# Kernel tuning notes

Measured on AMD Instinct MI355X. Metric: run time of the kernel, lower is better.

The kernel has to match this reference:

```python
import jax, jax.numpy as jnp
from jax import lax
import numpy as np

D_MODEL = 1024
BATCH = 4
SEQ = 8192
DEPTH = 2

N_A = DEPTH // 2
N_B = DEPTH - N_A
MEM_LEN = 256
MEM_HEADS = 4
MEM_DH = D_MODEL // (2 * MEM_HEADS)
MEM_WIDTH = MEM_HEADS * MEM_DH
GLA_HEADS = 4
GLA_DV = D_MODEL // (2 * GLA_HEADS)
GLA_DK = GLA_DV // 2
GLA_QK = GLA_HEADS * GLA_DK
GLA_V = GLA_HEADS * GLA_DV
GLA_RANK = 16
GLA_TAU = 16.0
GLA_CHUNK = 64
NSA_HEADS = 8
NSA_GROUPS = 2
NSA_HPG = NSA_HEADS // NSA_GROUPS
NSA_DH = D_MODEL // (2 * NSA_HEADS)
NSA_WIDTH = NSA_HEADS * NSA_DH
KV_WIDTH = NSA_GROUPS * NSA_DH
CMP_BLOCK = 32
CMP_STRIDE = 16
CMP_HIDDEN = 256
SEL_BLOCK = 64
SEL_TOPN = 16
WINDOW = 512
Q_BLOCK = 128
FFN_DIM = ((8 * D_MODEL // 3 + 127) // 128) * 128
CONV_WIDTH = 3
EPS = 1e-6
A_PROJ = 2 * GLA_QK + 2 * GLA_V + GLA_RANK + MEM_WIDTH
B_PROJ = NSA_WIDTH + 3 * NSA_HEADS + MEM_WIDTH
SHARED_KV_PROJ = 6 * KV_WIDTH


F32 = jnp.float32


def rmsnorm(x, g):
    xf = x.astype(F32)
    y = xf * lax.rsqrt(jnp.mean(xf * xf, axis=-1, keepdims=True) + EPS)
    return y.astype(x.dtype) * g


def split_cols(z, widths):
    idx = [int(i) for i in np.cumsum(widths)[:-1]]
    return jnp.split(z, idx, axis=-1)


def masked_softmax(s, mask):
    s = jnp.where(mask, s.astype(F32), -jnp.inf)
    m = jnp.max(s, axis=-1, keepdims=True)
    m = jnp.where(jnp.isfinite(m), m, 0.0)
    e = jnp.exp(s - m)
    return e / jnp.maximum(jnp.sum(e, axis=-1, keepdims=True), 1e-30)


def alibi_slopes(n):
    return jnp.exp2(-8.0 * jnp.arange(1, n + 1, dtype=F32) / n)


def mem_attend(mq, mem_k, mem_v):
    B, T, _ = mq.shape
    qh = mq.reshape(B, T, MEM_HEADS, MEM_DH) * (MEM_DH ** -0.5)
    s = jnp.einsum('bthd,bmhd->bhtm', qh, mem_k)
    p = jax.nn.softmax(s.astype(F32), axis=-1).astype(mem_v.dtype)
    return jnp.einsum('bhtm,bmhd->bthd', p, mem_v).reshape(B, T, MEM_WIDTH)


def gla_chunked(q, k, v, log_a):
    B, T, H, DK = q.shape
    DV = v.shape[-1]
    C = GLA_CHUNK
    NC = T // C

    def chunks(a):
        return a.astype(F32).reshape(B, NC, C, H, a.shape[-1]).transpose(1, 0, 3, 2, 4)

    causal = jnp.tril(jnp.ones((C, C), dtype=bool))[:, :, None]

    def step(S, inp):
        qc, kc, vc, gc = inp
        b = jnp.cumsum(gc, axis=2)
        b_last = b[:, :, -1:, :]
        o_inter = jnp.einsum('bhtd,bhde->bhte', qc * jnp.exp(b), S)
        decay = jnp.exp(jnp.where(causal, b[:, :, :, None, :] - b[:, :, None, :, :], -jnp.inf))
        attn = jnp.einsum('bhtd,bhsd,bhtsd->bhts', qc, kc, decay)
        o = o_inter + jnp.einsum('bhts,bhse->bhte', attn, vc)
        S = jnp.exp(b_last[:, :, 0, :])[..., None] * S + jnp.einsum('bhsd,bhse->bhde', kc * jnp.exp(b_last - b), vc)
        return S, o

    S0 = jnp.zeros((B, H, DK, DV), F32)
    _, o = lax.scan(step, S0, (chunks(q), chunks(k), chunks(v), chunks(log_a)))
    return o.transpose(1, 0, 3, 2, 4).reshape(B, T, H, DV)


def gla_layer_mix(h, mem_k, mem_v, w_in, w_alpha, b_alpha, g_head, w_out):
    B, T, _ = h.shape
    q, k, v, r, alr, mq = split_cols(h @ w_in, [GLA_QK, GLA_QK, GLA_V, GLA_V, GLA_RANK, MEM_WIDTH])
    q = q.reshape(B, T, GLA_HEADS, GLA_DK) * (GLA_DK ** -0.5)
    k = k.reshape(B, T, GLA_HEADS, GLA_DK)
    v = v.reshape(B, T, GLA_HEADS, GLA_DV)
    log_a = jax.nn.log_sigmoid((alr @ w_alpha + b_alpha).astype(F32)) / GLA_TAU
    log_a = log_a.reshape(B, T, GLA_HEADS, GLA_DK)
    o = gla_chunked(q, k, v, log_a).astype(h.dtype)
    o = rmsnorm(o, g_head).reshape(B, T, GLA_V) * jax.nn.silu(r)
    m = mem_attend(mq, mem_k, mem_v)
    return jnp.concatenate([o, m], axis=-1) @ w_out


def compress_blocks(a, pe, w1, w2):
    B, T, G, DH = a.shape
    n_sub = CMP_BLOCK // CMP_STRIDE
    sub = a.reshape(B, T // CMP_STRIDE, CMP_STRIDE, G, DH)
    ncmp = T // CMP_STRIDE - n_sub + 1
    blocks = jnp.concatenate([sub[:, i:i + ncmp] for i in range(n_sub)], axis=2)
    blocks = blocks + pe[:, None, :]
    flat = blocks.transpose(0, 1, 3, 2, 4).reshape(B, ncmp, G, CMP_BLOCK * DH)
    return jax.nn.gelu(flat @ w1) @ w2


def nsa_shared_kv(x, g_kv, w_kv, pe_k, pe_v, w_ck1, w_ck2, w_cv1, w_cv2):
    B, T, _ = x.shape
    kv = (rmsnorm(x, g_kv) @ w_kv).reshape(B, T, 6, NSA_GROUPS, NSA_DH)
    k_c, v_c, k_s, v_s, k_w, v_w = [kv[:, :, i] for i in range(6)]
    return (compress_blocks(k_c, pe_k, w_ck1, w_ck2), compress_blocks(v_c, pe_v, w_cv1, w_cv2),
            k_s, v_s, k_w, v_w)


def selection_overlap(ncmp, ns):
    cs = jnp.arange(ncmp) * CMP_STRIDE
    ss = jnp.arange(ns) * SEL_BLOCK
    ov = jnp.minimum(cs[:, None] + CMP_BLOCK, ss[None, :] + SEL_BLOCK) - jnp.maximum(cs[:, None], ss[None, :])
    return jnp.clip(ov, 0, None).astype(F32) / CMP_BLOCK


def nsa_attend(q, gates, k_cmp, v_cmp, k_slc, v_slc, k_win, v_win):
    B, T, H, DH = q.shape
    G, HPG = NSA_GROUPS, NSA_HPG
    nqb = T // Q_BLOCK
    ncmp = k_cmp.shape[1]
    ns = T // SEL_BLOCK
    n_sel = min(SEL_TOPN, ns)
    slope = alibi_slopes(H).reshape(G, HPG)[None, None, :, :, None]
    cmp_end = jnp.arange(ncmp) * CMP_STRIDE + CMP_BLOCK - 1
    overlap = selection_overlap(ncmp, ns)

    def to_blocks(a):
        return a.reshape(B, ns, SEL_BLOCK, G, DH).transpose(0, 3, 1, 2, 4)

    ks_b, vs_b = to_blocks(k_slc), to_blocks(v_slc)
    pad = ((0, 0), (WINDOW, 0), (0, 0), (0, 0))
    kw_pad, vw_pad = jnp.pad(k_win, pad), jnp.pad(v_win, pad)
    gather = jax.vmap(jax.vmap(lambda blocks, ix: blocks[ix]))
    sel_off = jnp.arange(SEL_BLOCK)
    win_off = jnp.arange(Q_BLOCK + WINDOW)
    blk = jnp.arange(ns)

    def one_block(inp):
        qi, gi, bi = inp
        t = bi * Q_BLOCK + jnp.arange(Q_BLOCK)
        dist_c = (t[:, None] - cmp_end[None, :])
        s = jnp.einsum('bqghd,bngd->bqghn', qi, k_cmp).astype(F32) - slope * dist_c.astype(F32)[None, :, None, None, :]
        p_c = masked_softmax(s, (dist_c >= 0)[None, :, None, None, :])
        o_c = jnp.einsum('bqghn,bngd->bqghd', p_c.astype(v_cmp.dtype), v_cmp)
        cur = t // SEL_BLOCK
        imp = jnp.einsum('bqghn,nj->bqgj', p_c, overlap)
        valid = (blk[None, :] <= cur[:, None])[None, :, None, :]
        forced = ((blk[None, :] == 0) | (blk[None, :] == cur[:, None]) | (blk[None, :] == cur[:, None] - 1))[None, :, None, :]
        imp = jnp.where(forced, jnp.inf, jnp.where(valid, imp, -jnp.inf))
        _, idx = lax.top_k(imp, n_sel)
        idx = idx.transpose(0, 2, 1, 3)
        kg = gather(ks_b, idx).reshape(B, G, Q_BLOCK, n_sel * SEL_BLOCK, DH)
        vg = gather(vs_b, idx).reshape(B, G, Q_BLOCK, n_sel * SEL_BLOCK, DH)
        pos = (idx[..., None] * SEL_BLOCK + sel_off).reshape(B, G, Q_BLOCK, n_sel * SEL_BLOCK)
        dist_s = (t[None, None, :, None] - pos).transpose(0, 2, 1, 3)[:, :, :, None, :]
        s = jnp.einsum('bqghd,bgqsd->bqghs', qi, kg).astype(F32) - slope * dist_s.astype(F32)
        p_s = masked_softmax(s, dist_s >= 0)
        o_s = jnp.einsum('bqghs,bgqsd->bqghd', p_s.astype(vg.dtype), vg)
        start = bi * Q_BLOCK
        kw = lax.dynamic_slice_in_dim(kw_pad, start, Q_BLOCK + WINDOW, axis=1)
        vw = lax.dynamic_slice_in_dim(vw_pad, start, Q_BLOCK + WINDOW, axis=1)
        kpos = start - WINDOW + win_off
        dist_w = t[:, None] - kpos[None, :]
        mask_w = ((dist_w >= 0) & (dist_w < WINDOW) & (kpos >= 0)[None, :])[None, :, None, None, :]
        s = jnp.einsum('bqghd,bkgd->bqghk', qi, kw).astype(F32) - slope * dist_w.astype(F32)[None, :, None, None, :]
        p_w = masked_softmax(s, mask_w)
        o_w = jnp.einsum('bqghk,bkgd->bqghd', p_w.astype(vw.dtype), vw)
        return gi[..., 0:1] * o_c + gi[..., 1:2] * o_s + gi[..., 2:3] * o_w

    qb = q.reshape(B, nqb, Q_BLOCK, G, HPG, DH).transpose(1, 0, 2, 3, 4, 5)
    gb = gates.reshape(B, nqb, Q_BLOCK, G, HPG, 3).transpose(1, 0, 2, 3, 4, 5).astype(q.dtype)
    out = lax.map(one_block, (qb, gb, jnp.arange(nqb)))
    return out.transpose(1, 0, 2, 3, 4, 5).reshape(B, T, H * DH)


def nsa_layer_mix(h, shared, mem_k, mem_v, w_in, w_out):
    B, T, _ = h.shape
    q, gl, mq = split_cols(h @ w_in, [NSA_WIDTH, 3 * NSA_HEADS, MEM_WIDTH])
    q = q.reshape(B, T, NSA_HEADS, NSA_DH) * (NSA_DH ** -0.5)
    gates = jax.nn.sigmoid(gl.reshape(B, T, NSA_HEADS, 3))
    o = nsa_attend(q, gates, *shared)
    m = mem_attend(mq, mem_k, mem_v)
    return jnp.concatenate([o, m], axis=-1) @ w_out


def conv_ffn(h, w_up, conv_w, conv_b, w_down):
    T = h.shape[1]
    a, b = jnp.split(h @ w_up, 2, axis=-1)
    a_pad = jnp.pad(a, ((0, 0), (CONV_WIDTH - 1, 0), (0, 0)))
    a = sum(a_pad[:, j:j + T] * conv_w[j] for j in range(CONV_WIDTH)) + conv_b
    return (jax.nn.silu(a) * b) @ w_down


def setup_inputs(seed: int = 0) -> dict:
    key = jax.random.key(seed)
    ks = jax.random.split(key, 26)

    def nrm(k, shape, scale):
        return jax.random.normal(k, shape, F32) * scale

    def gain(k, shape):
        return 1.0 + 0.02 * jax.random.normal(k, shape, F32)

    D = D_MODEL
    return {
        'x': nrm(ks[0], (BATCH, SEQ, D), 1.0),
        'mem': nrm(ks[1], (BATCH, MEM_LEN, D), 1.0),
        'g_mix': gain(ks[2], (DEPTH, D)),
        'g_ffn': gain(ks[3], (DEPTH, D)),
        'g_mem': gain(ks[4], (DEPTH, D)),
        'w_mem_kv': nrm(ks[5], (DEPTH, D, 2 * MEM_WIDTH), D ** -0.5),
        'w_up': nrm(ks[6], (DEPTH, D, 2 * FFN_DIM), D ** -0.5),
        'conv_w': nrm(ks[7], (DEPTH, CONV_WIDTH, FFN_DIM), CONV_WIDTH ** -0.5),
        'conv_b': nrm(ks[8], (DEPTH, FFN_DIM), 0.01),
        'w_down': nrm(ks[9], (DEPTH, FFN_DIM, D), FFN_DIM ** -0.5),
        'a_w_in': nrm(ks[10], (N_A, D, A_PROJ), D ** -0.5),
        'a_w_alpha': nrm(ks[11], (N_A, GLA_RANK, GLA_QK), GLA_RANK ** -0.5),
        'a_b_alpha': nrm(ks[12], (N_A, GLA_QK), 0.01),
        'a_g_head': gain(ks[13], (N_A, GLA_DV)),
        'a_w_out': nrm(ks[14], (N_A, GLA_V + MEM_WIDTH, D), (GLA_V + MEM_WIDTH) ** -0.5),
        'g_kv': gain(ks[15], (D,)),
# ... rest of the reference not shown
```

## Files before the change

kernel.hip:

```cpp
#include <hip/hip_runtime.h>
#include <cstdio>
#include <cstdint>
namespace pg8 {
#define PG8_LAS __attribute__((address_space(3)))
typedef unsigned short bf16_t;
typedef short bf16x8 __attribute__((ext_vector_type(8)));
typedef float f32x4 __attribute__((ext_vector_type(4)));
typedef unsigned u32x4 __attribute__((ext_vector_type(4)));
typedef unsigned u32x2 __attribute__((ext_vector_type(2)));
constexpr int BM = 256, BK = 64, HALF = 128, HTB = HALF * BK * 2  , STAGE_BYTES = 8 * HTB, NXCD = 8, WGM = 8;

__host__ __device__ __forceinline__ int lds_byte(int r, int c) { const int st = (r >> 4) * 2 + (c >> 5), rr = r & 15, cc = c & 31, ob = rr * 64 + cc * 2; return st * 1024 + (ob ^ (((ob >> 9) & 1) << 5)); }
__host__ __device__ __forceinline__ void stage_rc(int b, int& R, int& C) { const int st = b / 1024, sb = b % 1024, swz = sb ^ (((sb >> 9) & 1) << 5); R = (st >> 1) * 16 + swz / 64; C = (st & 1) * 32 + (swz % 64) / 2; }
__host__ __device__ __forceinline__ int perm32(int rho) { const int n = rho >> 4, i = rho & 15; return 8 * (i >> 2) + 4 * n + (i & 3); }

struct Unit { int pm, pn; };
struct Gemm { const bf16_t* A; const bf16_t* Bt; int M, N, K, lda; };

struct StaticOrder {
    int nM, nN, nwg, G, c;
    __host__ __device__ void init(int M, int N, int G_, int c_) { nM = M / BM; nN = N / BM; nwg = nM * nN; G = G_; c = c_; }
    __host__ __device__ bool next(int i, Unit& u) const {
        const long L = (long)i * G + c; if (L >= nwg) return false;
        int wgid = (int)L; { const int q = nwg / NXCD, r = nwg % NXCD, xcd = wgid % NXCD, off = wgid / NXCD; wgid = (xcd < r ? xcd * (q + 1) : r * (q + 1) + (xcd - r) * q) + off; }
// ... 840 lines not shown
        LAS float* Ltot = (LAS float*)(lds + NS_MAIN) + tid;
        const bf16* kcb = KCMP + (size_t)(bg * NCMPP) * 64; const bf16* vcb = KCMP + (size_t)(4096 + bg * NCMPP) * 64;
        const int nt = (4 * qt + 3 + 63) >> 6;
        float m = 0.f, l = 0.f;
#pragma unroll 1
        for (int st = 0; 2 * st < nt; ++st) {
            NSA_STAGE_BAR();
            { const int i2 = 2 * st + 2, sb = ((sp + st + 1) & 1) * 2; if (i2 < nt) { nsa_dma(kcb, nullptr, (nt - 1 - i2) * 64, lds, sb, wave, lane); if (i2 + 1 < nt) nsa_dma(kcb, nullptr, (nt - 2 - i2) * 64, lds, sb + 1, wave, lane); }
              else { nsa_dma(kcb, vcb, (nt - 1) * 64, lds, sb, wave, lane); if (nt > 1) nsa_dma(kcb, vcb, (nt - 2) * 64, lds, sb + 1, wave, lane); } }
#pragma unroll 1
            for (int h2 = 0; h2 < 2; ++h2) { const int it = 2 * st + h2; if (it >= nt) break; const int kt = nt - 1 - it, buf = ((sp + st) & 1) * 2 + h2;
                const int base = t - 31 - 16 * (64 * kt + 4 * hi);
                f32x16 p0, p1; nsa_bias<16>(p0, p1, base, slope2, m); qkt<4>(p0, p1, lds + NS_K + buf * 8192, qr, r32, hi);
                if (1024 * kt + 1039 > tmin) nsa_mask<16, false>(p0, p1, base);
                nsa_softmax<0>(p0, p1, m, l, nullptr); }
        }
        sp = (sp + ((nt + 1) >> 1)) & 1;
        l += __shfl_xor(l, 32);
        const float invl = 1.0f / fmaxf(l, 1e-30f);
        f32x16 o[2]; o[0] = (f32x16){}; o[1] = (f32x16){};
        const bf16* ksb = KVC + 2 * KVSTRIDE + (size_t)bg * 8192 * 64; const bf16* vsb = KVC + 3 * KVSTRIDE + (size_t)bg * 8192 * 64;
#pragma unroll 1
        for (int st = 0; 2 * st < nt; ++st) {
            NSA_STAGE_BAR();
            { const int i2 = 2 * st + 2, sb = ((sp + st + 1) & 1) * 2; if (i2 < nt) { nsa_dma(kcb, vcb, (nt - 1 - i2) * 64, lds, sb, wave, lane); if (i2 + 1 < nt) nsa_dma(kcb, vcb, (nt - 2 - i2) * 64, lds, sb + 1, wave, lane); }
              else { nsa_dma(ksb, vsb, cur * 64, lds, sb, wave, lane); if (cur > 0) nsa_dma(ksb, vsb, (cur - 1) * 64, lds, sb + 1, wave, lane); } }
#pragma unroll 1
            for (int h2 = 0; h2 < 2; ++h2) { const int it = 2 * st + h2; if (it >= nt) break; const int kt = nt - 1 - it, buf = ((sp + st) & 1) * 2 + h2;
                const int base = t - 31 - 16 * (64 * kt + 4 * hi);
                f32x16 p0, p1; nsa_bias<16>(p0, p1, base, slope2, m); qkt<4>(p0, p1, lds + NS_K + buf * 8192, qr, r32, hi);
                s16x4 vl[2][4], vh[2][4]; vfrag_issue<2>(vl, vh, lds + NS_V + buf * 8192, lane);
                if (1024 * kt + 1039 > tmin) nsa_mask<16, false>(p0, p1, base);
#pragma unroll
                for (int r = 0; r < 16; ++r) { p0[r] = __builtin_amdgcn_exp2f(p0[r]) * invl; p1[r] = __builtin_amdgcn_exp2f(p1[r]) * invl; }
#pragma unroll
                for (int pi = 0; pi < 2; ++pi)
#pragma unroll
                    for (int rg = 0; rg < 4; ++rg) { const f32x16& pp = pi ? p1 : p0; float v3 = 0.5f * pp[4 * rg + 3]; float vm = (pp[4 * rg] + pp[4 * rg + 1]) + (pp[4 * rg + 2] + v3);
                        vm += dpp_xor1(vm); vm += dpp_xor2(vm); v3 += dpp_xor1(v3); v3 += dpp_xor2(v3);
                        const int a = 16 * kt + 8 * pi + 2 * rg + hi;
                        if (hp == 0) { Lmain[ql * NS_PITCH + a] = vm; Lspill[ql * NS_PITCH + a] = v3; } }
                bf16x8 pa[4]; pack_p(pa, p0, p1);
                pv_frag<2>(o, vl, vh, pa); }
        }
        sp = (sp + ((nt + 1) >> 1)) & 1;
        __syncthreads();
#pragma unroll
        for (int db = 0; db < 2; ++db)
#pragma unroll
            for (int r = 0; r < 16; ++r) o[db][r] *= gate[0];
        {
            int q = tid >> 3, s8 = tid & 7; asm volatile("" : "+v"(q), "+v"(s8));
            unsigned mw0 = 0u, mw1 = 0u, mw2 = 0u, mw3 = 0u;
            if (cur < 16) { mw0 = (1u << (cur + 1)) - 1u; }
            else {
                float val[16];
#pragma unroll
                for (int k = 0; k < 16; ++k) { const int j = s8 + 8 * k;
                    val[k] = (j > cur) ? -INFINITY : ((j == 0 || j >= cur - 1) ? INFINITY : Lmain[q * NS_PITCH + j] + Lspill[q * NS_PITCH + j - 1]); }
#pragma unroll 1
                for (int round = 0; round < 16; ++round) {
                    float bv = val[0]; int bj = s8;
#pragma unroll
                    for (int k = 1; k < 16; ++k) { const bool gt = val[k] > bv; bv = gt ? val[k] : bv; bj = gt ? (s8 + 8 * k) : bj; }
#pragma unroll
                    for (int stp = 0; stp < 3; ++stp) {
                        const float ov = __int_as_float(stp == 0 ? __builtin_amdgcn_mov_dpp(__float_as_int(bv), 0xB1, 0xf, 0xf, true) : stp == 1 ? __builtin_amdgcn_mov_dpp(__float_as_int(bv), 0x4E, 0xf, 0xf, true) : __builtin_amdgcn_mov_dpp(__float_as_int(bv), 0x141, 0xf, 0xf, true));
                        const int oj = stp == 0 ? __builtin_amdgcn_mov_dpp(bj, 0xB1, 0xf, 0xf, true) : stp == 1 ? __builtin_amdgcn_mov_dpp(bj, 0x4E, 0xf, 0xf, true) : __builtin_amdgcn_mov_dpp(bj, 0x141, 0xf, 0xf, true);
                        const bool tk = (ov > bv) || (ov == bv && oj < bj); bv = tk ? ov : bv; bj = tk ? oj : bj; }
#pragma unroll
                    for (int k = 0; k < 16; ++k) val[k] = (bj == s8 + 8 * k) ? -INFINITY : val[k];
                    const unsigned bit = 1u << (bj & 31); const int wsel = bj >> 5;
                    mw0 |= (wsel == 0) ? bit : 0u; mw1 |= (wsel == 1) ? bit : 0u; mw2 |= (wsel == 2) ? bit : 0u; mw3 |= (wsel == 3) ? bit : 0u;
                }
            }
            if (s8 == 0) { Lmask[q * 4 + 0] = mw0; Lmask[q * 4 + 1] = mw1; Lmask[q * 4 + 2] = mw2; Lmask[q * 4 + 3] = mw3;
                atomicOr((unsigned*)&Lunion[0], mw0); atomicOr((unsigned*)&Lunion[1], mw1); atomicOr((unsigned*)&Lunion[2], mw2); atomicOr((unsigned*)&Lunion[3], mw3); }
        }
        __syncthreads();
        int nsel;
        { const unsigned u0 = Lunion[0], u1 = Lunion[1], u2 = Lunion[2], u3 = Lunion[3];
          nsel = __builtin_amdgcn_readfirstlane(__popc(u0) + __popc(u1) + __popc(u2) + __popc(u3));
          if (tid < 128) { const unsigned uw = (tid < 32) ? u0 : (tid < 64) ? u1 : (tid < 96) ? u2 : u3; const int bp = tid & 31;
              if ((uw >> bp) & 1u) { int pos = __popc(uw & ((1u << bp) - 1u)); if (tid >= 32) pos += __popc(u0); if (tid >= 64) pos += __popc(u1); if (tid >= 96) pos += __popc(u2); Lblist[pos] = tid; } } }
        const unsigned mq0 = Lmask[ql * 4 + 0], mq1 = Lmask[ql * 4 + 1], mq2 = Lmask[ql * 4 + 2], mq3 = Lmask[ql * 4 + 3];
        __syncthreads();
#pragma unroll
        for (int db = 0; db < 2; ++db)
#pragma unroll
            for (int r = 0; r < 16; ++r) Ltot[(db * 16 + r) * 512] = o[db][r];
        const bf16* kwb = KVC + 4 * KVSTRIDE + (size_t)bg * 8192 * 64; const bf16* vwb = KVC + 5 * KVSTRIDE + (size_t)bg * 8192 * 64;
        o[0] = (f32x16){}; o[1] = (f32x16){}; m = 0.f; l = 0.f;
#pragma unroll 1
        for (int st = 0; 2 * st < nsel; ++st) {
            NSA_STAGE_BAR();
            { const int i2 = 2 * st + 2, sb = ((sp + st + 1) & 1) * 2; if (i2 < nsel) { nsa_dma(ksb, vsb, __builtin_amdgcn_readfirstlane(Lblist[nsel - 1 - i2]) * 64, lds, sb, wave, lane); if (i2 + 1 < nsel) nsa_dma(ksb, vsb, __builtin_amdgcn_readfirstlane(Lblist[nsel - 2 - i2]) * 64, lds, sb + 1, wave, lane); }
              else { nsa_dma(kwb, vwb, qt * 64, lds, sb, wave, lane); if (qt > 0) nsa_dma(kwb, vwb, (qt - 1) * 64, lds, sb + 1, wave, lane); } }
#pragma unroll 1
            for (int h2 = 0; h2 < 2; ++h2) { const int i = 2 * st + h2; if (i >= nsel) break; const int j = __builtin_amdgcn_readfirstlane(Lblist[nsel - 1 - i]), buf = ((sp + st) & 1) * 2 + h2;
                const unsigned wj = (j < 32) ? mq0 : (j < 64) ? mq1 : (j < 96) ? mq2 : mq3; const bool selq = (wj >> (j & 31)) & 1u;
                const int base = t - (64 * j + 4 * hi);
                f32x16 p0, p1; nsa_bias<1>(p0, p1, base, slope2, m, selq);
                qkt<4>(p0, p1, lds + NS_K + buf * 8192, qr, r32, hi);
                s16x4 vl[2][4], vh[2][4]; vfrag_issue<2>(vl, vh, lds + NS_V + buf * 8192, lane);
                if (j == cur) nsa_mask<1, false>(p0, p1, base);
                nsa_softmax<2>(p0, p1, m, l, o);
                bf16x8 pa[4]; pack_p(pa, p0, p1);
                pv_frag<2>(o, vl, vh, pa); }
        }
        sp = (sp + ((nsel + 1) >> 1)) & 1;
        { l += __shfl_xor(l, 32); const float sc = gate[1] / fmaxf(l, 1e-30f);
#pragma unroll
          for (int db = 0; db < 2; ++db)
#pragma unroll
            for (int r = 0; r < 16; ++r) Ltot[(db * 16 + r) * 512] += sc * o[db][r]; }
        o[0] = (f32x16){}; o[1] = (f32x16){}; m = 0.f; l = 0.f;
        const int j0 = qt >= 8 ? qt - 8 : 0, nw = qt - j0 + 1;
#pragma unroll 1
        for (int st = 0; 2 * st < nw; ++st) {
            NSA_STAGE_BAR();
            if (st == 0 && ok_n) { const size_t rown_ = (size_t)(bgn >> 1) * T + qtn * 64 + ql; const int headn_ = (bgn & 1) * 4 + hp;
#pragma unroll
                for (int d0 = 0; d0 < 4; ++d0) qnx[d0] = *(const bf16x8*)(PB + rown_ * NPB + PB_Q + headn_ * 64 + d0 * 16 + hi * 8);
#pragma unroll
                for (int i = 0; i < 3; ++i) gnx[i] = PB[rown_ * NPB + PB_GL + headn_ * 3 + i]; }
            { const int i2 = 2 * st + 2, sb = ((sp + st + 1) & 1) * 2; if (i2 < nw) { nsa_dma(kwb, vwb, (qt - i2) * 64, lds, sb, wave, lane); if (i2 + 1 < nw) nsa_dma(kwb, vwb, (qt - i2 - 1) * 64, lds, sb + 1, wave, lane); }
              else if (ok_n) { const int ntn = (4 * qtn + 3 + 63) >> 6; const bf16* kcn = KCMP + (size_t)(bgn * NCMPP) * 64; nsa_dma(kcn, nullptr, (ntn - 1) * 64, lds, sb, wave, lane); if (ntn > 1) nsa_dma(kcn, nullptr, (ntn - 2) * 64, lds, sb + 1, wave, lane); } }
#pragma unroll 1
            for (int h2 = 0; h2 < 2; ++h2) { const int i = 2 * st + h2; if (i >= nw) break; const int j = qt - i, buf = ((sp + st) & 1) * 2 + h2;
                const int base = t - (64 * j + 4 * hi);
                f32x16 p0, p1; nsa_bias<1>(p0, p1, base, slope2, m); qkt<4>(p0, p1, lds + NS_K + buf * 8192, qr, r32, hi);
                s16x4 vl[2][4], vh[2][4]; vfrag_issue<2>(vl, vh, lds + NS_V + buf * 8192, lane);
                if (j == qt || j + 8 == qt) nsa_mask<1, true>(p0, p1, base);
                nsa_softmax<2>(p0, p1, m, l, o);
                bf16x8 pa[4]; pack_p(pa, p0, p1);
                pv_frag<2>(o, vl, vh, pa); }
        }
        sp = (sp + ((nw + 1) >> 1)) & 1;
        { l += __shfl_xor(l, 32); const float sc = gate[2] / fmaxf(l, 1e-30f);
          bf16* op = CAT + row * 1024 + head * 64;
#pragma unroll
          for (int db = 0; db < 2; ++db)
#pragma unroll
            for (int rg = 0; rg < 4; rg += 2) { v2u wp[2];
#pragma unroll
                for (int k = 0; k < 2; ++k) { const int r_ = 4 * (rg + k); const float v0 = Ltot[(db * 16 + r_) * 512] + sc * o[db][r_], v1 = Ltot[(db * 16 + r_ + 1) * 512] + sc * o[db][r_ + 1], v2 = Ltot[(db * 16 + r_ + 2) * 512] + sc * o[db][r_ + 2], v3 = Ltot[(db * 16 + r_ + 3) * 512] + sc * o[db][r_ + 3];
                    wp[k].x = cvtpk(v0, v1); wp[k].y = cvtpk(v2, v3); }
                st_pair16(op + 32 * db + 8 * rg, hi, wp[0], wp[1]); } }
    }
#undef NSA_UNIT
    __builtin_amdgcn_s_setprio(0);
    asm volatile("s_waitcnt vmcnt(0)" ::: "memory"); __syncthreads();
}
constexpr size_t WS_DS = WS_OG, WS_SP = WS_LA, WS_DEC = WS_R2 + 96 * MiB, WS_BC = WS_BND;
constexpr int GL_ALR = 0, GL_TOT = 4096  , GL_KE = 8192, GL_V = 40960;
static_assert(GL_V + 65536 <= LDSCTL_OFF, "GLA LDS map");
__device__ __forceinline__ void gla_dma_v(const bf16* PA, int row0, LAS unsigned char* lds, int wave, int lane) {
#pragma unroll
    for (int j = 0; j < 8; ++j) { const int pc = wave * 8 + j, h = pc >> 4, db = (pc >> 2) & 3, kg4 = pc & 3;
        dma16((const char*)(PA + (size_t)(row0 + kg4 * 16 + (lane >> 2)) * NPA + PA_V + h * 128 + db * 32) + (lane & 3) * 16, lds + GL_V + h * 16384 + db * 4096 + kg4 * 1024); }
}
__device__ __forceinline__ void ph_gla_local(Frame& F) {
    const bf16* PA = WSP(bf16, WS_R1); float* BC = WSP(float, WS_BC); bf16* DS = WSP(bf16, WS_DS); float* DEC = WSP(float, WS_DEC);
    const float* wa = in_ptr(I_AWALPHA); const float* ba = in_ptr(I_ABALPHA);
    const int lane = F.lane, wave = F.wave, tid = F.tid, r32 = lane & 31, hi = lane >> 5;
    LAS unsigned char* lds = F.lds; LAS float* Lalr = (LAS float*)(lds + GL_ALR); LAS float* Ltot = (LAS float*)(lds + GL_TOT);
    typedef float f32x2_ __attribute__((ext_vector_type(2)));
    const int cp = tid & 127, qtr = tid >> 7, ch = 2 * cp, h = ch >> 6, d = ch & 63;
    float w0[16], w1[16];
#pragma unroll
    for (int j = 0; j < 16; ++j) { const f32x2_ t_ = *(const f32x2_*)(wa + j * 256 + ch); w0[j] = t_.x; w1[j] = t_.y; }
    const f32x2_ bias2 = *(const f32x2_*)(ba + ch);
#pragma unroll 1
    for (int u = blockIdx.x; u < 512; u += F.G) {
        const int b = u >> 7, c = u & 127, row0 = b * T + c * 64;
        gla_dma_v(PA, row0, lds, wave, lane);
#pragma unroll
        for (int k = 0; k < 2; ++k) { const int idx = tid + 512 * k; Lalr[idx] = bf2f(PA[(size_t)(row0 + (idx >> 4)) * NPA + PA_ALR + (idx & 15)]); }
        unsigned kraw[16];
#pragma unroll
        for (int i = 0; i < 16; ++i) kraw[i] = *(const unsigned*)(PA + (size_t)(row0 + qtr * 16 + i) * NPA + PA_K + ch);
        LDS_WAIT(); __syncthreads();
        float b0[16], b1[16]; float run0 = 0.f, run1 = 0.f;
#pragma unroll
        for (int i = 0; i < 16; ++i) { const LAS f32x4* ap = (const LAS f32x4*)(Lalr + (qtr * 16 + i) * 16); const f32x4 a0 = ap[0], a1 = ap[1], a2 = ap[2], a3 = ap[3];
            const float z0 = bias2.x + a0.x * w0[0] + a0.y * w0[1] + a0.z * w0[2] + a0.w * w0[3] + a1.x * w0[4] + a1.y * w0[5] + a1.z * w0[6] + a1.w * w0[7] + a2.x * w0[8] + a2.y * w0[9] + a2.z * w0[10] + a2.w * w0[11] + a3.x * w0[12] + a3.y * w0[13] + a3.z * w0[14] + a3.w * w0[15];
            const float z1 = bias2.y + a0.x * w1[0] + a0.y * w1[1] + a0.z * w1[2] + a0.w * w1[3] + a1.x * w1[4] + a1.y * w1[5] + a1.z * w1[6] + a1.w * w1[7] + a2.x * w1[8] + a2.y * w1[9] + a2.z * w1[10] + a2.w * w1[11] + a3.x * w1[12] + a3.y * w1[13] + a3.z * w1[14] + a3.w * w1[15];
            const float ls0 = fminf(z0, 0.f) - __logf(1.0f + __expf(-fabsf(z0))), ls1 = fminf(z1, 0.f) - __logf(1.0f + __expf(-fabsf(z1)));
            run0 += ls0 * (1.0f / 16.0f); b0[i] = run0; run1 += ls1 * (1.0f / 16.0f); b1[i] = run1; }
        { f32x2_ t_; t_.x = run0; t_.y = run1; ((LAS f32x2_*)Ltot)[qtr * 128 + cp] = t_; }
        LDS_WAIT(); __syncthreads();
        float bl0, bl1;
        { const f32x2_ t0 = ((const LAS f32x2_*)Ltot)[cp], t1 = ((const LAS f32x2_*)Ltot)[128 + cp], t2 = ((const LAS f32x2_*)Ltot)[256 + cp], t3 = ((const LAS f32x2_*)Ltot)[384 + cp];
          const float o1x = t0.x, o2x = t0.x + t1.x, o3x = o2x + t2.x, o1y = t0.y, o2y = t0.y + t1.y, o3y = o2y + t2.y;
          bl0 = o3x + t3.x; bl1 = o3y + t3.y;
          const float off0 = qtr == 0 ? 0.f : qtr == 1 ? o1x : qtr == 2 ? o2x : o3x, off1 = qtr == 0 ? 0.f : qtr == 1 ? o1y : qtr == 2 ? o2y : o3y;
#pragma unroll
          for (int i = 0; i < 16; ++i) { b0[i] = off0 + b0[i]; b1[i] = off1 + b1[i]; } }
        LAS unsigned* ke = (LAS unsigned*)(lds + GL_KE + h * 8192 + (d >> 5) * 4096 + (d & 31) * 2);
        {
#pragma unroll
          for (int i = 0; i < 16; ++i) { const int t = qtr * 16 + i; ke[t * 16] = pk2(bflo(kraw[i]) * __expf(bl0 - b0[i]), bfhi(kraw[i]) * __expf(bl1 - b1[i])); }
#pragma unroll
          for (int i = 0; i < 16; ++i) { f32x2_ t_; t_.x = b0[i]; t_.y = b1[i]; *(f32x2_*)(BC + (size_t)(row0 + qtr * 16 + i) * 256 + ch) = t_; } }
        if (qtr == 3) { f32x2_ t_; t_.x = __expf(bl0); t_.y = __expf(bl1); *(f32x2_*)(DEC + ((size_t)(b * 4 + h) * 128 + c) * 64 + d) = t_; }
        asm volatile("s_waitcnt vmcnt(0)" ::: "memory"); LDS_WAIT(); __syncthreads();
        { const int hw = wave >> 1, nb = wave & 1;
          const unsigned lo_ = ((lane >> 4) & 1) * 32 + (lane & 3) * 8 + (8 * hi + ((lane & 15) >> 2)) * 64;
          const LAS unsigned char* kb = lds + GL_KE + hw * 8192 + nb * 4096 + lo_; const LAS unsigned char* vb = lds + GL_V + hw * 16384 + lo_;
          bf16x8 kf[4];
#pragma unroll
          for (int ks = 0; ks < 4; ++ks) { const s16x4 a = vtr(kb + ks * 1024), bq = vtr(kb + ks * 1024 + 256); kf[ks] = (bf16x8){a[0], a[1], a[2], a[3], bq[0], bq[1], bq[2], bq[3]}; }
          bf16* dsb = DS + ((size_t)(b * 4 + hw) * 128 + c) * 8192 + (size_t)r32 * 64 + nb * 32;
#pragma unroll
          for (int mb = 0; mb < 4; ++mb) { f32x16 acc = (f32x16){};
#pragma unroll
              for (int ks = 0; ks < 4; ++ks) { const s16x4 a = vtr(vb + mb * 4096 + ks * 1024), bq = vtr(vb + mb * 4096 + ks * 1024 + 256); const bf16x8 vf = {a[0], a[1], a[2], a[3], bq[0], bq[1], bq[2], bq[3]};
                  acc = __builtin_amdgcn_mfma_f32_32x32x16_bf16(kf[ks], vf, acc, 0, 0, 0); }
#pragma unroll
              for (int rg = 0; rg < 4; rg += 2) { v2u w, w2; w.x = cvtpk(acc[4 * rg], acc[4 * rg + 1]); w.y = cvtpk(acc[4 * rg + 2], acc[4 * rg + 3]); w2.x = cvtpk(acc[4 * rg + 4], acc[4 * rg + 5]); w2.y = cvtpk(acc[4 * rg + 6], acc[4 * rg + 7]);
                  st_pair16(dsb + (size_t)mb * 32 * 64 + 8 * rg, hi, w, w2); } } }
        __syncthreads();
    }
}
__device__ __forceinline__ void ph_gla_scan(Frame& F) {
    const bf16* __restrict__ DS = WSP(bf16, WS_DS); const float* __restrict__ DEC = WSP(float, WS_DEC); bf16* __restrict__ SP = WSP(bf16, WS_SP);
    typedef float f32x2_ __attribute__((ext_vector_type(2)));
    constexpr int NB_ = 32;
    if (F.tid >= 256) return;
#pragma unroll 1
    for (int i = blockIdx.x * 256 + F.tid; i < 16 * 128 * 32; i += F.G * 256) { const int dp = i & 31, e = (i >> 5) & 127, bh = i >> 12;
        const bf16* dsp = DS + (size_t)bh * 128 * 8192 + e * 64 + 2 * dp; const float* dcp = DEC + (size_t)bh * 128 * 64 + 2 * dp; bf16* spp = SP + (size_t)bh * 128 * 8192 + e * 64 + 2 * dp;
        float S0 = 0.f, S1 = 0.f; unsigned ds[NB_]; f32x2_ dc[NB_];
#pragma unroll
        for (int k = 0; k < NB_; ++k) { ds[k] = *(const unsigned*)(dsp + (size_t)k * 8192); dc[k] = *(const f32x2_*)(dcp + k * 64); }
#pragma unroll 1
        for (int c0 = 0; c0 < 128; c0 += NB_) { unsigned dn[NB_]; f32x2_ cn[NB_]; const int cn0 = c0 + NB_ < 128 ? c0 + NB_ : c0;
#pragma unroll
            for (int k = 0; k < NB_; ++k) { dn[k] = *(const unsigned*)(dsp + (size_t)(cn0 + k) * 8192); cn[k] = *(const f32x2_*)(dcp + (cn0 + k) * 64); }
#pragma unroll
            for (int k = 0; k < NB_; ++k) { *(unsigned*)(spp + (size_t)(c0 + k) * 8192) = pg8::cvt_pk_bf16(S0, S1); S0 = dc[k].x * S0 + bflo(ds[k]); S1 = dc[k].y * S1 + bfhi(ds[k]); }
#pragma unroll
            for (int k = 0; k < NB_; ++k) { ds[k] = dn[k]; dc[k] = cn[k]; } } }
}
__device__ __forceinline__ void ph_gla_out(Frame& F) {
    const bf16* __restrict__ PA = WSP(bf16, WS_R1); const float* __restrict__ BC = WSP(float, WS_BC); const bf16* __restrict__ SP = WSP(bf16, WS_SP); bf16* __restrict__ CAT = WSP(bf16, WS_CAT); const float* __restrict__ gh = in_ptr(I_AGHEAD);
    const int lane = F.lane, wave = F.wave, r32 = lane & 31, hi = lane >> 5;
    LAS unsigned char* lds = F.lds;
    typedef unsigned u32x4_t __attribute__((ext_vector_type(4)));
#pragma unroll 1
    for (int u = blockIdx.x; u < 512; u += F.G) {
        const int b = u >> 7, c = u & 127, row0 = b * T + c * 64, h = wave >> 1, tb = wave & 1, t = 32 * tb + r32;
        gla_dma_v(PA, row0, lds, wave, lane);
        u32x4_t qw[4]; f32x4 qb[4][2];
#pragma unroll
        for (int ks = 0; ks < 4; ++ks) { qw[ks] = *(const u32x4_t*)(PA + (size_t)(row0 + t) * NPA + PA_Q + h * 64 + 16 * ks + 8 * hi); const f32x4* bp = (const f32x4*)(BC + (size_t)(row0 + t) * 256 + h * 64 + 16 * ks + 8 * hi); qb[ks][0] = bp[0]; qb[ks][1] = bp[1]; }
        u32x4_t kw[4]; f32x4 kb[4][2];
#pragma unroll
        for (int ks = 0; ks < 4; ++ks) { kw[ks] = *(const u32x4_t*)(PA + (size_t)(row0 + r32) * NPA + PA_K + h * 64 + 16 * ks + 8 * hi); const f32x4* bp = (const f32x4*)(BC + (size_t)(row0 + r32) * 256 + h * 64 + 16 * ks + 8 * hi); kb[ks][0] = bp[0]; kb[ks][1] = bp[1]; }
        bf16x8 qr[4];
#pragma unroll
        for (int ks = 0; ks < 4; ++ks) { const u32x4_t w = qw[ks]; const f32x4 b0 = qb[ks][0], b1 = qb[ks][1];
            u32x4_t o_; o_.x = cvtpk(bflo(w.x) * 0.125f * __expf(b0.x), bfhi(w.x) * 0.125f * __expf(b0.y)); o_.y = cvtpk(bflo(w.y) * 0.125f * __expf(b0.z), bfhi(w.y) * 0.125f * __expf(b0.w));
            o_.z = cvtpk(bflo(w.z) * 0.125f * __expf(b1.x), bfhi(w.z) * 0.125f * __expf(b1.y)); o_.w = cvtpk(bflo(w.w) * 0.125f * __expf(b1.z), bfhi(w.w) * 0.125f * __expf(b1.w));
            qr[ks] = __builtin_bit_cast(bf16x8, o_); }
        f32x16 pT[2]; pT[0] = (f32x16){}; pT[1] = (f32x16){};
#pragma unroll
        for (int sb = 0; sb < 2; ++sb) { if (sb > tb) continue;
            bf16x8 kf[4];
#pragma unroll
            for (int ks = 0; ks < 4; ++ks) { const u32x4_t w = kw[ks]; const f32x4 b0 = kb[ks][0], b1 = kb[ks][1];
                u32x4_t o_; o_.x = cvtpk(bflo(w.x) * __expf(-b0.x), bfhi(w.x) * __expf(-b0.y)); o_.y = cvtpk(bflo(w.y) * __expf(-b0.z), bfhi(w.y) * __expf(-b0.w));
                o_.z = cvtpk(bflo(w.z) * __expf(-b1.x), bfhi(w.z) * __expf(-b1.y)); o_.w = cvtpk(bflo(w.w) * __expf(-b1.z), bfhi(w.w) * __expf(-b1.w));
                kf[ks] = __builtin_bit_cast(bf16x8, o_); }
            if (sb == 0 && tb == 1) {
#pragma unroll
                for (int ks = 0; ks < 4; ++ks) { kw[ks] = *(const u32x4_t*)(PA + (size_t)(row0 + 32 + r32) * NPA + PA_K + h * 64 + 16 * ks + 8 * hi); const f32x4* bp = (const f32x4*)(BC + (size_t)(row0 + 32 + r32) * 256 + h * 64 + 16 * ks + 8 * hi); kb[ks][0] = bp[0]; kb[ks][1] = bp[1]; } }
#pragma unroll
            for (int ks = 0; ks < 4; ++ks) pT[sb] = __builtin_amdgcn_mfma_f32_32x32x16_bf16(kf[ks], qr[ks], pT[sb], 0, 0, 0);
            if (sb == tb) {
#pragma unroll
                for (int r = 0; r < 16; ++r) pT[sb][r] = (crow(r, hi) <= r32) ? pT[sb][r] : 0.f; } }
        bf16x8 pa[4]; pack_p(pa, pT[0], pT[1]);
        f32x16 o[4];
        const bf16* spb = SP + ((size_t)(b * 4 + h) * 128 + c) * 8192 + (size_t)r32 * 64 + 8 * hi;
        { bf16x8 sf[4][4];
#pragma unroll
          for (int eb = 0; eb < 4; ++eb)
#pragma unroll
            for (int ks = 0; ks < 4; ++ks) sf[eb][ks] = *(const bf16x8*)(spb + (size_t)eb * 32 * 64 + 16 * ks);
#pragma unroll
          for (int eb = 0; eb < 4; ++eb) { o[eb] = (f32x16){};
#pragma unroll
            for (int ks = 0; ks < 4; ++ks) o[eb] = __builtin_amdgcn_mfma_f32_32x32x16_bf16(sf[eb][ks], qr[ks], o[eb], 0, 0, 0); } }
        const bf16* rp = PA + (size_t)(row0 + t) * NPA + PA_R + h * 128;
        v4u rw4[4][2];
#pragma unroll
        for (int eb = 0; eb < 4; ++eb)
#pragma unroll
            for (int rp2 = 0; rp2 < 2; ++rp2) rw4[eb][rp2] = *(const v4u*)(rp + 32 * eb + 16 * rp2 + 8 * hi);
        asm volatile("s_waitcnt vmcnt(0)" ::: "memory"); __syncthreads();
        { s16x4 vl[2][4], vh[2][4]; vfrag_issue<2>(vl, vh, lds + GL_V + h * 16384, lane); pv_frag<2>(o, vl, vh, pa);
          s16x4 vl2[2][4], vh2[2][4]; vfrag_issue<2>(vl2, vh2, lds + GL_V + h * 16384 + 8192, lane); pv_frag<2>(o + 2, vl2, vh2, pa); }
        float ss = 0.f;
#pragma unroll
        for (int eb = 0; eb < 4; ++eb)
#pragma unroll
            for (int r = 0; r < 16; ++r) ss += o[eb][r] * o[eb][r];
        ss += __shfl_xor(ss, 32);
        const float rs = __builtin_amdgcn_rsqf(ss * (1.0f / 128.0f) + 1e-6f);
        bf16* op = CAT + (size_t)(row0 + t) * 1024 + h * 128;
        v2u rw[4][4];
#pragma unroll
        for (int eb = 0; eb < 4; ++eb)
#pragma unroll
            for (int rp2 = 0; rp2 < 2; ++rp2) { const v4u w4 = rw4[eb][rp2];
                const auto r0 = __builtin_amdgcn_permlane32_swap(w4.x, w4.z, false, false); const auto r1 = __builtin_amdgcn_permlane32_swap(w4.y, w4.w, false, false);
                rw[eb][2 * rp2].x = r0[0]; rw[eb][2 * rp2].y = r1[0]; rw[eb][2 * rp2 + 1].x = r0[1]; rw[eb][2 * rp2 + 1].y = r1[1]; }
        f32x4 gv[4][4];
#pragma unroll
        for (int eb = 0; eb < 4; ++eb)
#pragma unroll
            for (int rg = 0; rg < 4; ++rg) gv[eb][rg] = *(const f32x4*)(gh + 32 * eb + 8 * rg + 4 * hi);
#pragma unroll
        for (int eb = 0; eb < 4; ++eb)
#pragma unroll
            for (int rg = 0; rg < 4; rg += 2) { v2u wp[2];
#pragma unroll
                for (int k = 0; k < 2; ++k) { const v2u w_ = rw[eb][rg + k]; const f32x4 g_ = gv[eb][rg + k]; const int r_ = 4 * (rg + k);
                    const float r0 = bflo(w_.x), r1 = bfhi(w_.x), r2 = bflo(w_.y), r3 = bfhi(w_.y);
                    const float y0 = o[eb][r_] * rs * g_.x * (r0 * pg8::sigmoid_f(r0)), y1 = o[eb][r_ + 1] * rs * g_.y * (r1 * pg8::sigmoid_f(r1)), y2 = o[eb][r_ + 2] * rs * g_.z * (r2 * pg8::sigmoid_f(r2)), y3 = o[eb][r_ + 3] * rs * g_.w * (r3 * pg8::sigmoid_f(r3));
                    wp[k].x = cvtpk(y0, y1); wp[k].y = cvtpk(y2, y3); }
                st_pair16(op + 32 * eb + 8 * rg, hi, wp[0], wp[1]); }
        __syncthreads();
    }
}
__device__ __forceinline__ void ph_ffn_fix(Frame& F, int layer) {
    typedef float f32x2_ __attribute__((ext_vector_type(2)));
    const float* __restrict__ bndA = WSP(float, WS_BND); const float* __restrict__ bndHA = WSP(float, WS_BND + BND_ONE); const float* __restrict__ bndHB = WSP(float, WS_BND + 2 * BND_ONE); bf16* __restrict__ H = WSP(bf16, WS_R1);
    const float* __restrict__ cw = in_ptr(I_CONVW) + (size_t)layer * 3 * FF; const float* __restrict__ cb = in_ptr(I_CONVB) + (size_t)layer * FF;
    const int gt = blockIdx.x * 512 + F.tid, NT = F.G * 512; constexpr int FP = FF / 2, NE = 512 * 2 * FP;
#pragma unroll 1
    for (int i0 = gt; i0 < NE; i0 += 4 * NT) {
        f32x2_ a0[4], pm1[4], pm2[4], h0[4], hb[4], w0[4], w1[4], w2[4], c0[4]; int fr_[4], G_[4], f_[4]; bool ok[4], first[4];
#pragma unroll
        for (int j = 0; j < 4; ++j) { const int idx = i0 + j * NT; ok[j] = idx < NE; const int id = ok[j] ? idx : 0; const int f = 2 * (id % FP), gr = id / FP, G = gr >> 1, fr = gr & 1; f_[j] = f; G_[j] = G; fr_[j] = fr; first[j] = (G & 127) == 0;
            const int Gp = first[j] ? G : G - 1; const size_t e = (size_t)gr * FF + f;
            a0[j] = *(const f32x2_*)(bndHA + e); hb[j] = *(const f32x2_*)(bndHB + e); pm1[j] = *(const f32x2_*)(bndA + ((size_t)Gp * 2 + 1) * FF + f); pm2[j] = *(const f32x2_*)(bndA + ((size_t)Gp * 2 + 0) * FF + f); h0[j] = *(const f32x2_*)(bndHA + ((size_t)G * 2) * FF + f);
            w0[j] = *(const f32x2_*)(cw + f); w1[j] = *(const f32x2_*)(cw + FF + f); w2[j] = *(const f32x2_*)(cw + 2 * FF + f); c0[j] = *(const f32x2_*)(cb + f); }
#pragma unroll
        for (int j = 0; j < 4; ++j) { if (!ok[j]) continue; float hv[2];
#pragma unroll
            for (int e = 0; e < 2; ++e) { const float p1 = first[j] ? 0.f : pm1[j][e], p2 = first[j] ? 0.f : pm2[j][e];
                const float a1 = fr_[j] ? h0[j][e] : p1, a2 = fr_[j] ? p1 : p2;
                const float cv = w0[j][e] * a2 + w1[j][e] * a1 + w2[j][e] * a0[j][e] + c0[j][e];
                hv[e] = cv / (1.0f + __expf(-cv)) * hb[j][e]; }
            *(unsigned*)(H + (size_t)(G_[j] * 64 + fr_[j]) * FF + f_[j]) = pk2(hv[0], hv[1]); }
    }
}
__device__ __forceinline__ void ph_cmp2(Frame& F) {
    const bf16* CH = WSP(bf16, WS_CH); bf16* KC = WSP(bf16, WS_KCMP); const bf16* W2 = WSP(bf16, WS_WC2);
    const int gw = blockIdx.x * NWAVES + F.wave, NGW = F.G * NWAVES, lane = F.lane, r32 = lane & 31, hi = lane >> 5;
#pragma unroll 1
    for (int u = gw; u < 512; u += NGW) { const int cb = u & 1, rb = (u >> 1) & 127, mlp = u >> 8;
        const bf16* ap = W2 + (size_t)(mlp * 64 + 32 * cb + r32) * 256 + 8 * hi; const bf16* bp = CH + ((size_t)mlp * 4096 + 32 * rb + r32) * 256 + 8 * hi;
        f32x16 acc = (f32x16){};
#pragma unroll
        for (int ks = 0; ks < 16; ++ks) acc = __builtin_amdgcn_mfma_f32_32x32x16_bf16(*(const bf16x8*)(ap + 16 * ks), *(const bf16x8*)(bp + 16 * ks), acc, 0, 0, 0);
        bf16* op = KC + ((size_t)mlp * 4096 + 32 * rb + r32) * 64 + 32 * cb;
#pragma unroll
        for (int rg = 0; rg < 4; rg += 2) { v2u w, w2; w.x = cvtpk(acc[4 * rg], acc[4 * rg + 1]); w.y = cvtpk(acc[4 * rg + 2], acc[4 * rg + 3]); w2.x = cvtpk(acc[4 * rg + 4], acc[4 * rg + 5]); w2.y = cvtpk(acc[4 * rg + 6], acc[4 * rg + 7]);
            st_pair16(op + 8 * rg, hi, w, w2); } }
}
__device__ __forceinline__ void ph_final(Frame& F, float* dst) {
    const float* __restrict__ SS = WSP(float, WS_SS); const float* gf = in_ptr(I_GFINAL);
    const int gw = blockIdx.x * NWAVES + F.wave, NGW = F.G * NWAVES, lane = F.lane;
    const bf16* __restrict__ XBp = WSP(bf16, WS_XB);
    f32x4 g[4];
#pragma unroll
    for (int j = 0; j < 4; ++j) g[j] = *((const f32x4*)gf + lane + 64 * j);
#pragma unroll 1
    for (int m0 = gw; m0 < M; m0 += 4 * NGW) {
        v2u xw[4][4]; f32x4 sv[4];
#pragma unroll
        for (int q = 0; q < 4; ++q) { const int m = (m0 + q * NGW) < M ? (m0 + q * NGW) : (M - 1); sv[q] = *(const f32x4*)(SS + (size_t)m * 16 + 4 * (lane & 3));
#pragma unroll
            for (int j = 0; j < 4; ++j) xw[q][j] = *((const GAS v2u*)(XBp + (size_t)m * D) + lane + 64 * j); }
#pragma unroll
        for (int q = 0; q < 4; ++q) { const int m = m0 + q * NGW; if (m >= M) break;
            float ssum = (sv[q].x + sv[q].y) + (sv[q].z + sv[q].w); ssum += __shfl_xor(ssum, 1); ssum += __shfl_xor(ssum, 2);
            const float rs = __builtin_amdgcn_rsqf(ssum * (1.0f / 1024.0f) + pg8::RMS_EPS);
#pragma unroll
            for (int j = 0; j < 4; ++j) { f32x4 o; o.x = bflo(xw[q][j].x) * rs * g[j].x; o.y = bfhi(xw[q][j].x) * rs * g[j].y; o.z = bflo(xw[q][j].y) * rs * g[j].z; o.w = bfhi(xw[q][j].y) * rs * g[j].w;
                ((GAS f32x4*)(dst + (size_t)m * D) + lane)[64 * j] = o; } }
    }
}

#ifndef MK_PHASE_LAUNCHES
#define MK_PHASE_LAUNCHES 0
#endif
constexpr int N_PHASES = 18;
#ifndef PH_MASK
#define PH_MASK 0x3ffff
#endif
#define PH_ON(k) (((PH_MASK) >> (k)) & 1)
struct Args { const float* in[26]; float* out; unsigned char* ws; int ph_lo, ph_hi; };
__global__ void __launch_bounds__(NWAVES * 64, 2) yoco_fwd(Args args) {
    extern __shared__ __attribute__((aligned(16))) unsigned char lds[];
    Frame F;
    F.lds = (LAS unsigned char*)lds;
    F.MISC = (volatile LAS unsigned*)(F.lds + MISC_OFF);
    F.tid = threadIdx.x; F.lane = F.tid & 63; F.wave = __builtin_amdgcn_readfirstlane(F.tid >> 6);
    F.G = gridDim.x;
    F.out = args.out; F.ws = args.ws; F.ctl = (gu32*)(args.ws + WS_CTL);
    for (int u = F.tid; u < (LDS_BYTES - LDSCTL_OFF) / 4; u += NWAVES * 64) ((LAS unsigned*)(F.lds + LDSCTL_OFF))[u] = 0u;
    __syncthreads();
    XcdBarrier bar; bar.bar = (unsigned*)(F.ctl + CW_BAR); bar.x = 0; bar.st = nullptr;
    if (!MK_PHASE_LAUNCHES) bar = xcd_barrier_post((unsigned*)(F.ctl + CW_BAR), F.MISC + 8);
    using pg8::Gemm; using pg8::StaticOrder;
    const int bx = (int)blockIdx.x;
#pragma unroll 1
    for (int p = args.ph_lo; p < args.ph_hi; ++p) {
        { int t_ = threadIdx.x; asm volatile("" : "+v"(t_)); F.tid = t_; F.lane = t_ & 63; F.wave = __builtin_amdgcn_readfirstlane(t_ >> 6); }
        { GAS unsigned char* w_ = (GAS unsigned char*)args.ws; int g_ = gridDim.x; asm volatile("" : "+s"(w_), "+s"(g_)); F.ws = (unsigned char*)w_; F.G = g_; }
        bf16* const XB = WSP(bf16, WS_XB); bf16* const CAT = WSP(bf16, WS_CAT); float* const SS = WSP(float, WS_SS); bf16* const R1 = WSP(bf16, WS_R1);
        switch (p) {
        case 0: if (PH_ON(0)) p0_prologue(F); break;
        case 1:
#pragma unroll 1
            for (int s = 0; s < 2 * PH_ON(1); ++s) {
                Gemm g = s ? Gemm{WSP(bf16, WS_MEMB), WSP(bf16, WS_WM), MROWS, 2048, D, D} : Gemm{XB, WSP(bf16, WS_WA), M, NPA, D, D};
                StaticOrder S; S.init(g.M, g.N, F.G, s ? (bx + 128) % F.G : bx);
                pg8::EpiScaleBf16 E = s ? pg8::EpiScaleBf16{WSP(bf16, WS_MKV), 2048, WSP(float, WS_SSM), 0, 0, 1.0f} : pg8::EpiScaleBf16{R1, NPA, SS, PA_MQ / 256, PA_MQ / 256 + 2, MEM_QSCALE};
                pg8::gemm_phase<pg8::EpiScaleBf16, StaticOrder, true, true>(F.lds, g, S, E);
            }
// ... 75 lines not shown
```

Measured before the change: 2.099 ms.

## Pre-scale GLA q/k by cumulative decay in place, drop fp32 BC buffer

The local GLA phase now writes the decay-scaled K (k*exp(-b)) and scaled Q (0.125*q*exp(b)) back into the projection buffer in bf16. The fp32 cumulative-decay buffer is no longer written. The output phase then loads ready-made bf16 MFMA operands directly, skipping the per-element exps and the fp32 BC reads. This removes substantial memory traffic and transcendental work across two phases. The cost is an extra Q read and Q/K write in the local phase, a possible precision change from rounding the scaled values to bf16, and a dependency on nothing else still reading the raw Q/K.

```diff
diff --git a/kernel.hip b/kernel.hip
--- a/kernel.hip
+++ b/kernel.hip
@@ -1016,7 +1016,7 @@
     __builtin_amdgcn_s_setprio(0);
     asm volatile("s_waitcnt vmcnt(0)" ::: "memory"); __syncthreads();
 }
-constexpr size_t WS_DS = WS_OG, WS_SP = WS_LA, WS_DEC = WS_R2 + 96 * MiB, WS_BC = WS_BND;
+constexpr size_t WS_DS = WS_OG, WS_SP = WS_LA, WS_DEC = WS_R2 + 96 * MiB;
 constexpr int GL_ALR = 0, GL_TOT = 4096  , GL_KE = 8192, GL_V = 40960;
 static_assert(GL_V + 65536 <= LDSCTL_OFF, "GLA LDS map");
 __device__ __forceinline__ void gla_dma_v(const bf16* PA, int row0, LAS unsigned char* lds, int wave, int lane) {
@@ -1025,7 +1025,7 @@
         dma16((const char*)(PA + (size_t)(row0 + kg4 * 16 + (lane >> 2)) * NPA + PA_V + h * 128 + db * 32) + (lane & 3) * 16, lds + GL_V + h * 16384 + db * 4096 + kg4 * 1024); }
 }
 __device__ __forceinline__ void ph_gla_local(Frame& F) {
-    const bf16* PA = WSP(bf16, WS_R1); float* BC = WSP(float, WS_BC); bf16* DS = WSP(bf16, WS_DS); float* DEC = WSP(float, WS_DEC);
+    bf16* PA = WSP(bf16, WS_R1); bf16* DS = WSP(bf16, WS_DS); float* DEC = WSP(float, WS_DEC);
     const float* wa = in_ptr(I_AWALPHA); const float* ba = in_ptr(I_ABALPHA);
     const int lane = F.lane, wave = F.wave, tid = F.tid, r32 = lane & 31, hi = lane >> 5;
     LAS unsigned char* lds = F.lds; LAS float* Lalr = (LAS float*)(lds + GL_ALR); LAS float* Ltot = (LAS float*)(lds + GL_TOT);
@@ -1044,6 +1044,9 @@
         unsigned kraw[16];
 #pragma unroll
         for (int i = 0; i < 16; ++i) kraw[i] = *(const unsigned*)(PA + (size_t)(row0 + qtr * 16 + i) * NPA + PA_K + ch);
+        unsigned qraw[16];
+#pragma unroll
+        for (int i = 0; i < 16; ++i) qraw[i] = *(const unsigned*)(PA + (size_t)(row0 + qtr * 16 + i) * NPA + PA_Q + ch);
         LDS_WAIT(); __syncthreads();
         float b0[16], b1[16]; float run0 = 0.f, run1 = 0.f;
 #pragma unroll
@@ -1066,7 +1069,9 @@
 #pragma unroll
           for (int i = 0; i < 16; ++i) { const int t = qtr * 16 + i; ke[t * 16] = pk2(bflo(kraw[i]) * __expf(bl0 - b0[i]), bfhi(kraw[i]) * __expf(bl1 - b1[i])); }
 #pragma unroll
-          for (int i = 0; i < 16; ++i) { f32x2_ t_; t_.x = b0[i]; t_.y = b1[i]; *(f32x2_*)(BC + (size_t)(row0 + qtr * 16 + i) * 256 + ch) = t_; } }
+          for (int i = 0; i < 16; ++i) { bf16* rowp = PA + (size_t)(row0 + qtr * 16 + i) * NPA + ch;
+              *(unsigned*)(rowp + PA_K) = pg8::cvt_pk_bf16(bflo(kraw[i]) * __expf(-b0[i]), bfhi(kraw[i]) * __expf(-b1[i]));
+              *(unsigned*)(rowp + PA_Q) = pg8::cvt_pk_bf16(bflo(qraw[i]) * 0.125f * __expf(b0[i]), bfhi(qraw[i]) * 0.125f * __expf(b1[i])); } }
         if (qtr == 3) { f32x2_ t_; t_.x = __expf(bl0); t_.y = __expf(bl1); *(f32x2_*)(DEC + ((size_t)(b * 4 + h) * 128 + c) * 64 + d) = t_; }
         asm volatile("s_waitcnt vmcnt(0)" ::: "memory"); LDS_WAIT(); __syncthreads();
         { const int hw = wave >> 1, nb = wave & 1;
@@ -1108,7 +1113,7 @@
             for (int k = 0; k < NB_; ++k) { ds[k] = dn[k]; dc[k] = cn[k]; } } }
 }
 __device__ __forceinline__ void ph_gla_out(Frame& F) {
-    const bf16* __restrict__ PA = WSP(bf16, WS_R1); const float* __restrict__ BC = WSP(float, WS_BC); const bf16* __restrict__ SP = WSP(bf16, WS_SP); bf16* __restrict__ CAT = WSP(bf16, WS_CAT); const float* __restrict__ gh = in_ptr(I_AGHEAD);
+    const bf16* __restrict__ PA = WSP(bf16, WS_R1); const bf16* __restrict__ SP = WSP(bf16, WS_SP); bf16* __restrict__ CAT = WSP(bf16, WS_CAT); const float* __restrict__ gh = in_ptr(I_AGHEAD);
     const int lane = F.lane, wave = F.wave, r32 = lane & 31, hi = lane >> 5;
     LAS unsigned char* lds = F.lds;
     typedef unsigned u32x4_t __attribute__((ext_vector_type(4)));
@@ -1116,35 +1121,24 @@
     for (int u = blockIdx.x; u < 512; u += F.G) {
         const int b = u >> 7, c = u & 127, row0 = b * T + c * 64, h = wave >> 1, tb = wave & 1, t = 32 * tb + r32;
         gla_dma_v(PA, row0, lds, wave, lane);
-        u32x4_t qw[4]; f32x4 qb[4][2];
-#pragma unroll
-        for (int ks = 0; ks < 4; ++ks) { qw[ks] = *(const u32x4_t*)(PA + (size_t)(row0 + t) * NPA + PA_Q + h * 64 + 16 * ks + 8 * hi); const f32x4* bp = (const f32x4*)(BC + (size_t)(row0 + t) * 256 + h * 64 + 16 * ks + 8 * hi); qb[ks][0] = bp[0]; qb[ks][1] = bp[1]; }
-        u32x4_t kw[4]; f32x4 kb[4][2];
-#pragma unroll
-        for (int ks = 0; ks < 4; ++ks) { kw[ks] = *(const u32x4_t*)(PA + (size_t)(row0 + r32) * NPA + PA_K + h * 64 + 16 * ks + 8 * hi); const f32x4* bp = (const f32x4*)(BC + (size_t)(row0 + r32) * 256 + h * 64 + 16 * ks + 8 * hi); kb[ks][0] = bp[0]; kb[ks][1] = bp[1]; }
-        bf16x8 qr[4];
-#pragma unroll
-        for (int ks = 0; ks < 4; ++ks) { const u32x4_t w = qw[ks]; const f32x4 b0 = qb[ks][0], b1 = qb[ks][1];
-            u32x4_t o_; o_.x = cvtpk(bflo(w.x) * 0.125f * __expf(b0.x), bfhi(w.x) * 0.125f * __expf(b0.y)); o_.y = cvtpk(bflo(w.y) * 0.125f * __expf(b0.z), bfhi(w.y) * 0.125f * __expf(b0.w));
-            o_.z = cvtpk(bflo(w.z) * 0.125f * __expf(b1.x), bfhi(w.z) * 0.125f * __expf(b1.y)); o_.w = cvtpk(bflo(w.w) * 0.125f * __expf(b1.z), bfhi(w.w) * 0.125f * __expf(b1.w));
-            qr[ks] = __builtin_bit_cast(bf16x8, o_); }
+        bf16x8 qr[4], kf0[4];
+#pragma unroll
+        for (int ks = 0; ks < 4; ++ks) { qr[ks] = *(const bf16x8*)(PA + (size_t)(row0 + t) * NPA + PA_Q + h * 64 + 16 * ks + 8 * hi); kf0[ks] = *(const bf16x8*)(PA + (size_t)(row0 + r32) * NPA + PA_K + h * 64 + 16 * ks + 8 * hi); }
         f32x16 pT[2]; pT[0] = (f32x16){}; pT[1] = (f32x16){};
-#pragma unroll
-        for (int sb = 0; sb < 2; ++sb) { if (sb > tb) continue;
-            bf16x8 kf[4];
-#pragma unroll
-            for (int ks = 0; ks < 4; ++ks) { const u32x4_t w = kw[ks]; const f32x4 b0 = kb[ks][0], b1 = kb[ks][1];
-                u32x4_t o_; o_.x = cvtpk(bflo(w.x) * __expf(-b0.x), bfhi(w.x) * __expf(-b0.y)); o_.y = cvtpk(bflo(w.y) * __expf(-b0.z), bfhi(w.y) * __expf(-b0.w));
-                o_.z = cvtpk(bflo(w.z) * __expf(-b1.x), bfhi(w.z) * __expf(-b1.y)); o_.w = cvtpk(bflo(w.w) * __expf(-b1.z), bfhi(w.w) * __expf(-b1.w));
-                kf[ks] = __builtin_bit_cast(bf16x8, o_); }
-            if (sb == 0 && tb == 1) {
-#pragma unroll
-                for (int ks = 0; ks < 4; ++ks) { kw[ks] = *(const u32x4_t*)(PA + (size_t)(row0 + 32 + r32) * NPA + PA_K + h * 64 + 16 * ks + 8 * hi); const f32x4* bp = (const f32x4*)(BC + (size_t)(row0 + 32 + r32) * 256 + h * 64 + 16 * ks + 8 * hi); kb[ks][0] = bp[0]; kb[ks][1] = bp[1]; } }
-#pragma unroll
-            for (int ks = 0; ks < 4; ++ks) pT[sb] = __builtin_amdgcn_mfma_f32_32x32x16_bf16(kf[ks], qr[ks], pT[sb], 0, 0, 0);
-            if (sb == tb) {
-#pragma unroll
-                for (int r = 0; r < 16; ++r) pT[sb][r] = (crow(r, hi) <= r32) ? pT[sb][r] : 0.f; } }
+        if (tb == 1) { bf16x8 kf1[4];
+#pragma unroll
+            for (int ks = 0; ks < 4; ++ks) kf1[ks] = *(const bf16x8*)(PA + (size_t)(row0 + 32 + r32) * NPA + PA_K + h * 64 + 16 * ks + 8 * hi);
+#pragma unroll
+            for (int ks = 0; ks < 4; ++ks) pT[0] = __builtin_amdgcn_mfma_f32_32x32x16_bf16(kf0[ks], qr[ks], pT[0], 0, 0, 0);
+#pragma unroll
+            for (int ks = 0; ks < 4; ++ks) pT[1] = __builtin_amdgcn_mfma_f32_32x32x16_bf16(kf1[ks], qr[ks], pT[1], 0, 0, 0);
+#pragma unroll
+            for (int r = 0; r < 16; ++r) pT[1][r] = (crow(r, hi) <= r32) ? pT[1][r] : 0.f;
+        } else {
+#pragma unroll
+            for (int ks = 0; ks < 4; ++ks) pT[0] = __builtin_amdgcn_mfma_f32_32x32x16_bf16(kf0[ks], qr[ks], pT[0], 0, 0, 0);
+#pragma unroll
+            for (int r = 0; r < 16; ++r) pT[0][r] = (crow(r, hi) <= r32) ? pT[0][r] : 0.f; }
         bf16x8 pa[4]; pack_p(pa, pT[0], pT[1]);
         f32x16 o[4];
         const bf16* spb = SP + ((size_t)(b * 4 + h) * 128 + c) * 8192 + (size_t)r32 * 64 + 8 * hi;
```

Result: no change. 2.088 ms (-0.5%).
